# Optimization experiments

Measured on AMD Instinct MI355X. Metric: run time of the kernel, lower is better.

Reference implementation:

```python
"""One layer of a hybrid decoder trunk with parallel head groups (Hymba-style).

The normalised residual stream feeds ONE combined input projection whose columns are
partitioned between two token mixers running side by side in the same layer:
  * HGRN2 group: 4 heads, state expansion 128 (state 128x128 per head), chunkwise
    gated linear recurrence with a per-layer learned forget-gate lower bound.
  * RG-LRU group (Griffin recurrent block): width 512, causal depthwise conv (width 4),
    block-diagonal recurrence / input gates (8 blocks), real-gated linear recurrence,
    GeLU gate branch.
The two group outputs are concatenated (512 + 512 = mixing width 1024) and mapped back
to the residual stream by ONE output projection. Then a pre-norm SwiGLU FFN, and a
final RMSNorm.

Input  x: (BATCH, SEQ, D_MODEL) float32
Output  : (BATCH, SEQ, D_MODEL)
"""
import jax, jax.numpy as jnp
from jax import lax

D_MODEL = 1024
BATCH = 8
SEQ = 4096
DEPTH = 1

HG_HEADS = 4
HG_KDIM = 128
HG_VDIM = 128
HG_WIDTH = HG_HEADS * HG_KDIM
CHUNK = 32
LRU_WIDTH = 512
LRU_BLOCKS = 8
LRU_BLOCK_DIM = LRU_WIDTH // LRU_BLOCKS
CONV_WIDTH = 4
LRU_C = 8.0
D_MIX = HG_WIDTH + LRU_WIDTH
D_IN = 4 * HG_WIDTH + 2 * LRU_WIDTH
D_FF = -(-8 * D_MODEL // (3 * 256)) * 256
EPS = 1e-6


def rms_norm(x, w):
    xf = x.astype(jnp.float32)
    y = xf * lax.rsqrt(jnp.mean(xf * xf, axis=-1, keepdims=True) + EPS)
    return (y * w.astype(jnp.float32)).astype(x.dtype)


def hgrn2_mix(q, f_logit, i, g, lb, norm_w):
    """HGRN2: S_t = diag(f_t) S_{t-1} + (1 - f_t) i_t^T, o_t = S_t^T q_t, chunkwise.
    q, f_logit: (B,S,H*K); i, g: (B,S,H*V); lb: (H*K,) lower bound in [0,1)."""
    B, S, _ = q.shape
    out_dtype = q.dtype
    qf = jax.nn.silu(q.astype(jnp.float32))
    f = lb + (1.0 - lb) * jax.nn.sigmoid(f_logit.astype(jnp.float32))
    log_f = jnp.log(f)
    k = 1.0 - f
    v = i.astype(jnp.float32)
    n_chunks = S // CHUNK

    def to_chunks(t, d):
        return t.reshape(B, n_chunks, CHUNK, HG_HEADS, d).transpose(1, 0, 3, 2, 4)

    qc, kc, gc, vc = to_chunks(qf, HG_KDIM), to_chunks(k, HG_KDIM), to_chunks(log_f, HG_KDIM), to_chunks(v, HG_VDIM)
    causal = jnp.tril(jnp.ones((CHUNK, CHUNK), dtype=bool))

    def step(state, xs):
        q_, k_, lg, v_ = xs
        b = jnp.cumsum(lg, axis=-2)
        b_last = b[..., -1:, :]
        q_dec = q_ * jnp.exp(b)
        k_dec = k_ * jnp.exp(-b)
        scores = jnp.where(causal, jnp.einsum('bhtk,bhsk->bhts', q_dec, k_dec), 0.0)
        o = jnp.einsum('bhts,bhsv->bhtv', scores, v_) + jnp.einsum('bhtk,bhkv->bhtv', q_dec, state)
        k_state = k_ * jnp.exp(b_last - b)
        new_state = jnp.exp(b_last)[..., 0, :, None] * state + jnp.einsum('bhsk,bhsv->bhkv', k_state, v_)
        return new_state, o

    state0 = jnp.zeros((B, HG_HEADS, HG_KDIM, HG_VDIM), jnp.float32)
    _, o = lax.scan(step, state0, (qc, kc, gc, vc))
    o = o.transpose(1, 0, 3, 2, 4).reshape(B, S, HG_HEADS, HG_VDIM)
    o = o * lax.rsqrt(jnp.mean(o * o, axis=-1, keepdims=True) + EPS) * norm_w.astype(jnp.float32)
    o = o * jax.nn.silu(g.astype(jnp.float32).reshape(B, S, HG_HEADS, HG_VDIM))
    return o.reshape(B, S, HG_WIDTH).astype(out_dtype)


def rglru_mix(xb, gate_b, conv_w, conv_b, wa, ba, wx, bx, a_param):
    """Griffin recurrent block: causal conv -> RG-LRU, times GeLU gate branch.
    xb, gate_b: (B,S,W); conv_w: (CONV_WIDTH,W); wa, wx: (NB,BD,BD)."""
    B, S, W = xb.shape
    out_dtype = xb.dtype
    x_pad = jnp.pad(xb, ((0, 0), (CONV_WIDTH - 1, 0), (0, 0)))
    xc = conv_b + sum(x_pad[:, tap:tap + S] * conv_w[tap] for tap in range(CONV_WIDTH))
    xc = xc.astype(jnp.float32)
    xblk = xc.reshape(B, S, LRU_BLOCKS, LRU_BLOCK_DIM)
    r = jax.nn.sigmoid(jnp.einsum('bsnd,nde->bsne', xblk, wa.astype(jnp.float32)).reshape(B, S, W) + ba)
    ig = jax.nn.sigmoid(jnp.einsum('bsnd,nde->bsne', xblk, wx.astype(jnp.float32)).reshape(B, S, W) + bx)
    log_a = -LRU_C * r * jax.nn.softplus(-a_param.astype(jnp.float32))
    a = jnp.exp(log_a)
    b_in = jnp.sqrt(-jnp.expm1(2.0 * log_a)) * (ig * xc)

    def combine(lhs, rhs):
        a1, b1 = lhs
        a2, b2 = rhs
        return a1 * a2, a2 * b1 + b2

    _, h = lax.associative_scan(combine, (a, b_in), axis=1)
    y = h * jax.nn.gelu(gate_b.astype(jnp.float32), approximate=True)
    return y.astype(out_dtype)


def setup_inputs(seed: int = 0) -> dict:
    key = jax.random.key(seed)
    ks = jax.random.split(key, 20)
    f32 = jnp.float32
    nrm = lambda k, shape, scale: (jax.random.normal(k, shape, f32) * scale)
    s_lru = jax.random.uniform(ks[12], (DEPTH, LRU_WIDTH), f32, 0.9, 0.999) ** (1.0 / LRU_C)
    return {
        'x': nrm(ks[0], (BATCH, SEQ, D_MODEL), 1.0),
        'mix_norm_w': 1.0 + nrm(ks[1], (DEPTH, D_MODEL), 0.02),
        'w_in': nrm(ks[2], (DEPTH, D_MODEL, D_IN), D_MODEL ** -0.5),
        'hg_lb': nrm(ks[3], (DEPTH + 1, HG_WIDTH), 0.5),
        'hg_norm_w': 1.0 + nrm(ks[4], (DEPTH, HG_VDIM), 0.02),
        'conv_w': nrm(ks[5], (DEPTH, CONV_WIDTH, LRU_WIDTH), CONV_WIDTH ** -0.5),
        'conv_b': nrm(ks[6], (DEPTH, LRU_WIDTH), 0.02),
        'lru_wa': nrm(ks[7], (DEPTH, LRU_BLOCKS, LRU_BLOCK_DIM, LRU_BLOCK_DIM), LRU_BLOCK_DIM ** -0.5),
        'lru_ba': nrm(ks[8], (DEPTH, LRU_WIDTH), 0.02),
        'lru_wx': nrm(ks[9], (DEPTH, LRU_BLOCKS, LRU_BLOCK_DIM, LRU_BLOCK_DIM), LRU_BLOCK_DIM ** -0.5),
        'lru_bx': nrm(ks[10], (DEPTH, LRU_WIDTH), 0.02),
        'lru_a': jnp.log(s_lru) - jnp.log1p(-s_lru),
        'w_out': nrm(ks[11], (DEPTH, D_MIX, D_MODEL), D_MIX ** -0.5),
        'ffn_norm_w': 1.0 + nrm(ks[13], (DEPTH, D_MODEL), 0.02),
        'w_gate_up': nrm(ks[14], (DEPTH, D_MODEL, 2 * D_FF), D_MODEL ** -0.5),
        'w_down': nrm(ks[15], (DEPTH, D_FF, D_MODEL), D_FF ** -0.5),
        'final_norm_w': 1.0 + nrm(ks[16], (D_MODEL,), 0.02),
    }


def reference(x, mix_norm_w, w_in, hg_lb, hg_norm_w, conv_w, conv_b, lru_wa, lru_ba,
              lru_wx, lru_bx, lru_a, w_out, ffn_norm_w, w_gate_up, w_down, final_norm_w):
    lb_all = jnp.cumsum(jax.nn.softmax(hg_lb.astype(jnp.float32), axis=0), axis=0)
    h = x
    for l in range(DEPTH):
        xn = rms_norm(h, mix_norm_w[l])
        proj = jnp.einsum('bsd,de->bse', xn, w_in[l])
        q, f_logit, i_v, g, lru_x, lru_gate = jnp.split(
            proj, [HG_WIDTH, 2 * HG_WIDTH, 3 * HG_WIDTH, 4 * HG_WIDTH, 4 * HG_WIDTH + LRU_WIDTH], axis=-1)
        o_hg = hgrn2_mix(q, f_logit, i_v, g, lb_all[l], hg_norm_w[l])
        o_lru = rglru_mix(lru_x, lru_gate, conv_w[l], conv_b[l], lru_wa[l], lru_ba[l],
                          lru_wx[l], lru_bx[l], lru_a[l])
        mixed = jnp.concatenate([o_hg, o_lru], axis=-1)
        h = h + jnp.einsum('bse,ed->bsd', mixed, w_out[l])
        hn = rms_norm(h, ffn_norm_w[l])
        gate, up = jnp.split(jnp.einsum('bsd,df->bsf', hn, w_gate_up[l]), 2, axis=-1)
        h = h + jnp.einsum('bsf,fd->bsd', jax.nn.silu(gate) * up, w_down[l])
    return rms_norm(h, final_norm_w)
```

## Files before the change

### kernel.hip

```cpp
#include <hip/hip_runtime.h>
#include <hip/hip_cooperative_groups.h>
#include <cstdio>
#include <cstdint>
namespace cg = cooperative_groups;

#define LAS __attribute__((address_space(3)))
#define DI __device__ __forceinline__
typedef unsigned short bf16_t;
typedef short bf16x8 __attribute__((ext_vector_type(8)));
typedef float f32x4 __attribute__((ext_vector_type(4)));
typedef float f32x2 __attribute__((ext_vector_type(2)));
typedef unsigned u32x4 __attribute__((ext_vector_type(4)));
typedef unsigned u32x2 __attribute__((ext_vector_type(2)));

#ifndef MK_N_LAUNCHES
#define MK_N_LAUNCHES 1
#endif

constexpr int BATCH = 8, SEQ = 4096, DM = 1024, M = BATCH * SEQ;
constexpr int DIN = 3072, DFF = 2816, NGU = 2 * DFF;
constexpr float EPS = 1e-6f;
constexpr int NPH = 8;

constexpr size_t MiB = 1u << 20;
// ... 138 lines not shown
#undef PG8_BAR
#undef PG8_SCHED
}
}

typedef f32x4 AccT[2][2][4][2];

struct EpiG1 {
    static constexpr bool PERM = true;
    bf16_t *QD, *KD, *KS, *VV, *GS, *LX, *LG; float* BL; const float* hg_lb;
    __device__ __forceinline__ void operator()(const AccT& acc, const pg8::Unit& u, int wr, int wc, int fr, int fq) const {
        const int row0 = u.pm * 256 + wr * 64 + fr;
        if (u.pn < 4) {
            const int h = u.pn, kc = h * 128 + wc * 32 + 8 * fq;
            float lbv[8], olb[8];
#pragma unroll
            for (int j = 0; j < 8; ++j) { const float a0 = hg_lb[kc + j], a1 = hg_lb[512 + kc + j]; lbv[j] = frcp(1.f + fexp(a1 - a0)); olb[j] = 1.f - lbv[j]; }
#pragma unroll
            for (int ai = 0; ai < 2; ++ai)
#pragma unroll
                for (int cp = 0; cp < 2; ++cp) {
                    unsigned qd[2][4], kd[2][4], ks[2][4]; float bl[8];
#pragma unroll
                    for (int n = 0; n < 2; ++n)
#pragma unroll
                        for (int e2 = 0; e2 < 2; ++e2) {
                            float oq[2][2], ok[2][2], os[2][2];
#pragma unroll
                            for (int ee = 0; ee < 2; ++ee) {
                                const int e = e2 * 2 + ee, j = 4 * n + e;
                                const float x0 = acc[ai][1][2 * cp][n][e], x1 = acc[ai][1][2 * cp + 1][n][e];
                                const float e0 = fexp(-x0), e1 = fexp(-x1), i0 = frcp(1.f + e0), i1 = frcp(1.f + e1);
                                const float f0 = lbv[j] + olb[j] * i0, f1 = lbv[j] + olb[j] * i1;
                                const float k0 = 1.f - f0, k1 = 1.f - f1;
                                const float p0 = scan16(__logf(f0)); const float t0 = row_last(p0);
                                const float p1 = scan16(__logf(f1)) + t0; const float bt = row_last(p1);
                                bl[j] = bt;
                                const float q0 = acc[ai][0][2 * cp][n][e], q1 = acc[ai][0][2 * cp + 1][n][e];
                                oq[0][ee] = q0 * sigm(q0) * fexp(p0); oq[1][ee] = q1 * sigm(q1) * fexp(p1);
                                ok[0][ee] = k0 * fexp(-p0); ok[1][ee] = k1 * fexp(-p1);
                                os[0][ee] = k0 * fexp(bt - p0); os[1][ee] = k1 * fexp(bt - p1);
                            }
#pragma unroll
                            for (int mm = 0; mm < 2; ++mm) { qd[mm][2 * n + e2] = cvt_pk_bf16(oq[mm][0], oq[mm][1]); kd[mm][2 * n + e2] = cvt_pk_bf16(ok[mm][0], ok[mm][1]); ks[mm][2 * n + e2] = cvt_pk_bf16(os[mm][0], os[mm][1]); }
                        }
#pragma unroll
                    for (int mm = 0; mm < 2; ++mm) {
                        const size_t off = (size_t)(row0 + ai * 128 + (2 * cp + mm) * 16) * 512 + kc;
                        *(u32x4*)(QD + off) = (u32x4){qd[mm][0], qd[mm][1], qd[mm][2], qd[mm][3]};
                        *(u32x4*)(KD + off) = (u32x4){kd[mm][0], kd[mm][1], kd[mm][2], kd[mm][3]};
                        *(u32x4*)(KS + off) = (u32x4){ks[mm][0], ks[mm][1], ks[mm][2], ks[mm][3]};
                    }
                    if (fr == 15) {
                        const int rc = (u.pm * 256 + ai * 128 + wr * 64 + cp * 32) >> 5;
                        float* bp = BL + (size_t)rc * 512 + kc;
                        *(f32x4*)bp = (f32x4){bl[0], bl[1], bl[2], bl[3]}; *(f32x4*)(bp + 4) = (f32x4){bl[4], bl[5], bl[6], bl[7]};
                    }
                }
        } else {
            const int t = (u.pn - 4) >> 1;
            bf16_t* dst = VV + (size_t)t * (size_t)(16u << 20);
            const int colb = ((u.pn - 4) & 1) * 256 + wc * 32 + 8 * fq;
#pragma unroll
            for (int ai = 0; ai < 2; ++ai)
#pragma unroll
                for (int m = 0; m < 4; ++m)
#pragma unroll
                    for (int bj = 0; bj < 2; ++bj) {
                        float v[8];
#pragma unroll
                        for (int n = 0; n < 2; ++n)
#pragma unroll
                            for (int e = 0; e < 4; ++e) { float x = acc[ai][bj][m][n][e];
                                if (t == 1) x = x * sigm(x);
                                else if (t == 3) { const float z = 1.5957691216f * (x + 0.044715f * x * x * x); x = x * sigm(z); }
                                v[4 * n + e] = x; }
                        const size_t off = (size_t)(row0 + ai * 128 + m * 16) * 512 + colb + bj * 128;
                        *(u32x4*)(dst + off) = (u32x4){cvt_pk_bf16(v[0], v[1]), cvt_pk_bf16(v[2], v[3]), cvt_pk_bf16(v[4], v[5]), cvt_pk_bf16(v[6], v[7])};
                    }
        }
    }
};

template <bool WRITE_B>
struct EpiRes {
    static constexpr bool PERM = true;
    const float* base; float* out; bf16_t* outb; float* part;
    __device__ __forceinline__ void operator()(const AccT& acc, const pg8::Unit& u, int wr, int wc, int fr, int fq) const {
        const int row0 = u.pm * 256 + wr * 64 + fr, colt = u.pn * 256 + wc * 32 + 8 * fq;
#pragma unroll
        for (int ai = 0; ai < 2; ++ai)
#pragma unroll
            for (int m = 0; m < 4; ++m) {
                const int row = row0 + ai * 128 + m * 16; float ss = 0.f;
#pragma unroll
                for (int bj = 0; bj < 2; ++bj) {
                    const size_t off = (size_t)row * DM + colt + bj * 128;
                    const f32x4 v0 = acc[ai][bj][m][0] + *(const f32x4*)(base + off), v1 = acc[ai][bj][m][1] + *(const f32x4*)(base + off + 4);
                    *(f32x4*)(out + off) = v0; *(f32x4*)(out + off + 4) = v1;
                    if (WRITE_B) *(u32x4*)(outb + off) = (u32x4){cvt_pk_bf16(v0[0], v0[1]), cvt_pk_bf16(v0[2], v0[3]), cvt_pk_bf16(v1[0], v1[1]), cvt_pk_bf16(v1[2], v1[3])};
                    ss += (v0[0] * v0[0] + v0[1] * v0[1]) + (v0[2] * v0[2] + v0[3] * v0[3]) + (v1[0] * v1[0] + v1[1] * v1[1]) + (v1[2] * v1[2] + v1[3] * v1[3]);
                }
                ss += __shfl_xor(ss, 16); ss += __shfl_xor(ss, 32);
                if (fq == 0) part[(size_t)row * 16 + u.pn * 4 + wc] = ss;
            }
    }
};

struct EpiG3 {
    static constexpr bool PERM = true;
    const float* part; bf16_t* ACT;
    __device__ __forceinline__ void operator()(const AccT& acc, const pg8::Unit& u, int wr, int wc, int fr, int fq) const {
        const int row0 = u.pm * 256 + wr * 64 + fr, col = u.pn * 128 + wc * 32 + 8 * fq;
#pragma unroll
        for (int ai = 0; ai < 2; ++ai)
#pragma unroll
            for (int m = 0; m < 4; ++m) {
                const int row = row0 + ai * 128 + m * 16;
                const f32x4* pp = (const f32x4*)(part + (size_t)row * 16);
                const f32x4 s4 = (pp[0] + pp[1]) + (pp[2] + pp[3]);
                const float rs = __builtin_amdgcn_rsqf(((s4[0] + s4[1]) + (s4[2] + s4[3])) * (1.f / DM) + EPS);
                float v[8];
#pragma unroll
                for (int n = 0; n < 2; ++n)
#pragma unroll
                    for (int e = 0; e < 4; ++e) { const float g = acc[ai][0][m][n][e] * rs, up = acc[ai][1][m][n][e] * rs; v[4 * n + e] = g * sigm(g) * up; }
                *(u32x4*)(ACT + (size_t)row * DFF + col) = (u32x4){cvt_pk_bf16(v[0], v[1]), cvt_pk_bf16(v[2], v[3]), cvt_pk_bf16(v[4], v[5]), cvt_pk_bf16(v[6], v[7])};
            }
    }
};

struct Args { const float* in[17]; float* out; unsigned char* ws; int ph_lo, ph_hi; };
enum { I_X = 0, I_MIXNW, I_WIN, I_HGLB, I_HGNW, I_CONVW, I_CONVB, I_WA, I_BA, I_WX, I_BX, I_LRUA, I_WOUT, I_FFNNW, I_WGU, I_WDN, I_FINW };

DI unsigned f2bf(float f) { unsigned u = __builtin_bit_cast(unsigned, f); return (u + 0x7fffu + ((u >> 16) & 1u)) >> 16; }
DI unsigned pk2(float lo, float hi) { return f2bf(lo) | (f2bf(hi) << 16); }
DI void p0_transpose_item(const float* W, int K, int N, bf16_t* WT, int kb, int n0, int dst_n0, const float* kscale, LAS float* scr, int lane) {
    const int k0 = 64 * kb;
#pragma unroll 8
    for (int i = 0; i < 32; ++i) { const int kk = 2 * i + (lane >> 5); float w = W[(size_t)(k0 + kk) * N + n0 + (lane & 31)]; if (kscale) w *= kscale[k0 + kk]; scr[kk * 33 + (lane & 31)] = w; }
    asm volatile("s_waitcnt lgkmcnt(0)" ::: "memory");
    const int c = lane & 7;
#pragma unroll
    for (int j = 0; j < 4; ++j) { const int n = (lane >> 3) + 8 * j; const LAS float* s = scr + (8 * c) * 33 + n;
        u32x4 o; o.x = pk2(s[0 * 33], s[1 * 33]); o.y = pk2(s[2 * 33], s[3 * 33]); o.z = pk2(s[4 * 33], s[5 * 33]); o.w = pk2(s[6 * 33], s[7 * 33]);
        *(u32x4*)(WT + (size_t)(dst_n0 + n) * K + k0 + 8 * c) = o; }
    asm volatile("s_waitcnt lgkmcnt(0)" ::: "memory");
}
DI void p0_prologue(const Args& a, LAS unsigned char* lds, int wave, int lane) {
    LAS float* scr = (LAS float*)(lds + wave * 16384);
    const int gw = blockIdx.x * 8 + wave, NGW = gridDim.x * 8;
    unsigned char* ws = a.ws;
    constexpr int I_IN = (DM / 64) * (DIN / 32), I_OUT = (DM / 64) * (DM / 32), I_GU = (DM / 64) * (NGU / 32), I_DN = (DFF / 64) * (DM / 32);
    for (int it = gw; it < I_IN + I_OUT + I_GU + I_DN; it += NGW) {
        int r = it;
        if (r < I_IN) { const int nblk = DIN / 32, kb = r / nblk, n0 = 32 * (r % nblk); int d;
            if (n0 < 512) d = 256 * (n0 >> 7) + (n0 & 127); else if (n0 < 1024) { const int x = n0 - 512; d = 256 * (x >> 7) + 128 + (x & 127); } else d = n0;
            p0_transpose_item(a.in[I_WIN], DM, DIN, (bf16_t*)(ws + WS_WIN), kb, n0, d, nullptr, scr, lane); continue; }
        r -= I_IN;
        if (r < I_OUT) { const int nblk = DM / 32, kb = r / nblk, n0 = 32 * (r % nblk);
            p0_transpose_item(a.in[I_WOUT], DM, DM, (bf16_t*)(ws + WS_WOUT), kb, n0, n0, nullptr, scr, lane); continue; }
        r -= I_OUT;
        if (r < I_GU) { const int nblk = NGU / 32, kb = r / nblk, n0 = 32 * (r % nblk); int d;
            if (n0 < DFF) d = 256 * (n0 >> 7) + (n0 & 127); else { const int x = n0 - DFF; d = 256 * (x >> 7) + 128 + (x & 127); }
            p0_transpose_item(a.in[I_WGU], DM, NGU, (bf16_t*)(ws + WS_WGU), kb, n0, d, a.in[I_FFNNW], scr, lane); continue; }
        r -= I_GU;
        { const int nblk = DM / 32, kb = r / nblk, n0 = 32 * (r % nblk);
            p0_transpose_item(a.in[I_WDN], DFF, DM, (bf16_t*)(ws + WS_WDN), kb, n0, n0, nullptr, scr, lane); }
    }
    const float* x = a.in[I_X]; const float* nw = a.in[I_MIXNW]; bf16_t* XN = (bf16_t*)(ws + WS_XN);
    f32x4 w4[4];
#pragma unroll
    for (int j = 0; j < 4; ++j) w4[j] = ((const f32x4*)nw)[lane + 64 * j];
    for (int m = gw; m < M; m += NGW) {
        const f32x4* xr = (const f32x4*)(x + (size_t)m * DM) + lane;
        f32x4 v[4]; float s = 0.f;
#pragma unroll
        for (int j = 0; j < 4; ++j) { v[j] = xr[64 * j]; s += (v[j][0] * v[j][0] + v[j][1] * v[j][1]) + (v[j][2] * v[j][2] + v[j][3] * v[j][3]); }
        const float rstd = __builtin_amdgcn_rsqf(wave_sum(s) * (1.f / DM) + EPS);
        u32x2* o8 = (u32x2*)(XN + (size_t)m * DM) + lane;
#pragma unroll
        for (int j = 0; j < 4; ++j) { const f32x4 y = v[j] * rstd * w4[j]; o8[64 * j] = (u32x2){cvt_pk_bf16(y[0], y[1]), cvt_pk_bf16(y[2], y[3])}; }
    }
}

#define MFMA16(a, b, c) __builtin_amdgcn_mfma_f32_16x16x32_bf16((a), (b), (c), 0, 0, 0)
template <bool PC>
DI void hgrn_unit(LAS unsigned char* lds, const Args& a, int bh, int sc, int tid, int wid, int lane) {
    unsigned char* ws = a.ws;
    const bf16_t* QD = (const bf16_t*)(ws + WS_QD); const bf16_t* KD = (const bf16_t*)(ws + WS_KD); const bf16_t* KS = (const bf16_t*)(ws + WS_KS);
    const bf16_t* VV = (const bf16_t*)(ws + WS_VV); const bf16_t* GS = (const bf16_t*)(ws + WS_GS); bf16_t* MIXED = (bf16_t*)(ws + WS_MIXED);
    const float* BL = (const float*)(ws + WS_BL); float* SA = (float*)(ws + WS_SA); float* BLS = (float*)(ws + WS_BLS);
    const int b = bh >> 2, h = bh & 3, colb = h * 128, r = lane & 15, q = lane >> 4;
    LAS bf16_t* Qd = (LAS bf16_t*)lds; LAS bf16_t* Kd = (LAS bf16_t*)(lds + 8704); LAS bf16_t* Kst = (LAS bf16_t*)(lds + 17408); LAS bf16_t* Vt = (LAS bf16_t*)(lds + 27648);
    LAS bf16_t* St = (LAS bf16_t*)(lds + 37888); LAS float* RS = (LAS float*)(lds + 72704);
    const size_t row_base = (size_t)b * SEQ + (size_t)sc * 512;
    f32x4 S[8];
#pragma unroll
    for (int kb = 0; kb < 8; ++kb) S[kb] = (f32x4){0.f, 0.f, 0.f, 0.f};
    if (PC) {
        for (int sp = 0; sp < sc; ++sp) {
            const float* sa = SA + ((size_t)(bh * 8 + sp) * 8 + wid) * 2048; const float* bs = BLS + (size_t)(bh * 8 + sp) * 128;
#pragma unroll
            for (int kb = 0; kb < 8; ++kb) { const f32x4 d = *(const f32x4*)(bs + 16 * kb + 4 * q); const f32x4 v = *(const f32x4*)(sa + (kb * 64 + lane) * 4);
                S[kb] = (f32x4){S[kb][0] * fexp(d[0]) + v[0], S[kb][1] * fexp(d[1]) + v[1], S[kb][2] * fexp(d[2]) + v[2], S[kb][3] * fexp(d[3]) + v[3]}; }
        }
#pragma unroll
        for (int kb = 0; kb < 8; ++kb) *(LAS u32x2*)(St + (16 * wid + r) * 136 + 16 * kb + 4 * q) = (u32x2){cvt_pk_bf16(S[kb][0], S[kb][1]), cvt_pk_bf16(S[kb][2], S[kb][3])};
    }
    float blsum = 0.f;
    const int lr = tid & 31, lc = tid >> 5;
    u32x4 gq, gk, gs, gv;
    { const size_t off = (row_base + lr) * 512 + colb + lc * 8;
      if (PC) { gq = *(const u32x4*)(QD + off); gk = *(const u32x4*)(KD + off); }
      gs = *(const u32x4*)(KS + off); gv = *(const u32x4*)(VV + off); }
    f32x4 nwv = (f32x4){0.f, 0.f, 0.f, 0.f};
    if (PC) nwv = *(const f32x4*)(a.in[I_HGNW] + 16 * wid + 4 * q);
    for (int c = 0; c < 16; ++c) {
        __syncthreads();
        if (PC) { *(LAS u32x4*)(Qd + lr * 136 + lc * 8) = gq; *(LAS u32x4*)(Kd + lr * 136 + lc * 8) = gk; }
#pragma unroll
        for (int j = 0; j < 4; ++j) {
            Kst[(lc * 8 + 2 * j) * 40 + lr] = (bf16_t)(gs[j] & 0xffffu); Kst[(lc * 8 + 2 * j + 1) * 40 + lr] = (bf16_t)(gs[j] >> 16);
            Vt[(lc * 8 + 2 * j) * 40 + lr] = (bf16_t)(gv[j] & 0xffffu); Vt[(lc * 8 + 2 * j + 1) * 40 + lr] = (bf16_t)(gv[j] >> 16);
        }
        __syncthreads();
        if (c + 1 < 16) { const size_t off = (row_base + (c + 1) * 32 + lr) * 512 + colb + lc * 8;
            if (PC) { gq = *(const u32x4*)(QD + off); gk = *(const u32x4*)(KD + off); }
            gs = *(const u32x4*)(KS + off); gv = *(const u32x4*)(VV + off); }
        const size_t chunk_g = (row_base >> 5) + c;
        const float* blp = BL + chunk_g * 512 + colb;
        f32x4 dk[8];
#pragma unroll
        for (int kb = 0; kb < 8; ++kb) dk[kb] = *(const f32x4*)(blp + 16 * kb + 4 * q);
        if (!PC) { if (tid < 128) blsum += blp[tid]; }
        f32x4 o[2];
        if (PC) {
            bf16x8 qf[2][4];
#pragma unroll
            for (int tb = 0; tb < 2; ++tb)
#pragma unroll
                for (int ks = 0; ks < 4; ++ks) qf[tb][ks] = *(const LAS bf16x8*)(Qd + (16 * tb + r) * 136 + 32 * ks + 8 * q);
            f32x4 p00 = (f32x4){0.f, 0.f, 0.f, 0.f}, p01 = p00, p11 = p00;
#pragma unroll
            for (int ks = 0; ks < 4; ++ks) {
                const bf16x8 a0 = *(const LAS bf16x8*)(Kd + r * 136 + 32 * ks + 8 * q), a1 = *(const LAS bf16x8*)(Kd + (16 + r) * 136 + 32 * ks + 8 * q);
                p00 = MFMA16(a0, qf[0][ks], p00); p01 = MFMA16(a0, qf[1][ks], p01); p11 = MFMA16(a1, qf[1][ks], p11);
            }
#pragma unroll
            for (int i = 0; i < 4; ++i) if (r < 4 * q + i) { p00[i] = 0.f; p11[i] = 0.f; }
            u32x4 b0w = (u32x4){cvt_pk_bf16(p00[0], p00[1]), cvt_pk_bf16(p00[2], p00[3]), 0u, 0u};
            u32x4 b1w = (u32x4){cvt_pk_bf16(p01[0], p01[1]), cvt_pk_bf16(p01[2], p01[3]), cvt_pk_bf16(p11[0], p11[1]), cvt_pk_bf16(p11[2], p11[3])};
            const bf16x8 pb0 = __builtin_bit_cast(bf16x8, b0w), pb1 = __builtin_bit_cast(bf16x8, b1w);
            const u32x2 v0 = *(const LAS u32x2*)(Vt + (16 * wid + r) * 40 + 4 * q), v1 = *(const LAS u32x2*)(Vt + (16 * wid + r) * 40 + 16 + 4 * q);
            const bf16x8 av = __builtin_bit_cast(bf16x8, (u32x4){v0[0], v0[1], v1[0], v1[1]});
            o[0] = MFMA16(av, pb0, ((f32x4){0.f, 0.f, 0.f, 0.f})); o[1] = MFMA16(av, pb1, ((f32x4){0.f, 0.f, 0.f, 0.f}));
#pragma unroll
            for (int ks = 0; ks < 4; ++ks) { const bf16x8 sa = *(const LAS bf16x8*)(St + (16 * wid + r) * 136 + 32 * ks + 8 * q);
                o[0] = MFMA16(sa, qf[0][ks], o[0]); o[1] = MFMA16(sa, qf[1][ks], o[1]); }
#pragma unroll
            for (int tb = 0; tb < 2; ++tb) { float ss = (o[tb][0] * o[tb][0] + o[tb][1] * o[tb][1]) + (o[tb][2] * o[tb][2] + o[tb][3] * o[tb][3]);
                ss += __shfl_xor(ss, 16); ss += __shfl_xor(ss, 32); if (q == 0) RS[wid * 32 + 16 * tb + r] = ss; }
        }
        { const bf16x8 bv = *(const LAS bf16x8*)(Vt + (16 * wid + r) * 40 + 8 * q);
#pragma unroll
          for (int kb = 0; kb < 8; ++kb) { const bf16x8 ak = *(const LAS bf16x8*)(Kst + (16 * kb + r) * 40 + 8 * q);
              const f32x4 sd = (f32x4){S[kb][0] * fexp(dk[kb][0]), S[kb][1] * fexp(dk[kb][1]), S[kb][2] * fexp(dk[kb][2]), S[kb][3] * fexp(dk[kb][3])};
              S[kb] = MFMA16(ak, bv, sd); }
          if (PC) {
#pragma unroll
              for (int kb = 0; kb < 8; ++kb) *(LAS u32x2*)(St + (16 * wid + r) * 136 + 16 * kb + 4 * q) = (u32x2){cvt_pk_bf16(S[kb][0], S[kb][1]), cvt_pk_bf16(S[kb][2], S[kb][3])};
          } }
        if (PC) {
            __syncthreads();
#pragma unroll
            for (int tb = 0; tb < 2; ++tb) { const int t = 16 * tb + r; float tot = 0.f;
#pragma unroll
                for (int w = 0; w < 8; ++w) tot += RS[w * 32 + t];
                const float rstd = __builtin_amdgcn_rsqf(tot * (1.f / 128.f) + EPS);
                const size_t row = row_base + c * 32 + t;
                const u32x2 g2 = *(const u32x2*)(GS + row * 512 + colb + 16 * wid + 4 * q);
                const float y0 = o[tb][0] * rstd * nwv[0] * bflo(g2[0]), y1 = o[tb][1] * rstd * nwv[1] * bfhi(g2[0]), y2 = o[tb][2] * rstd * nwv[2] * bflo(g2[1]), y3 = o[tb][3] * rstd * nwv[3] * bfhi(g2[1]);
                *(u32x2*)(MIXED + row * DM + colb + 16 * wid + 4 * q) = (u32x2){cvt_pk_bf16(y0, y1), cvt_pk_bf16(y2, y3)}; }
        }
    }
    if (!PC) {
        float* sa = SA + ((size_t)(bh * 8 + sc) * 8 + wid) * 2048;
#pragma unroll
        for (int kb = 0; kb < 8; ++kb) *(f32x4*)(sa + (kb * 64 + lane) * 4) = S[kb];
        if (tid < 128) BLS[(size_t)(bh * 8 + sc) * 128 + tid] = blsum;
    }
    __syncthreads();
}

template <bool PC>
DI void lru_unit(LAS unsigned char* lds, const Args& a, int b, int n, int seg, int tid, int wid, int lane) {
    unsigned char* ws = a.ws;
    const bf16_t* LX = (const bf16_t*)(ws + WS_LX); const bf16_t* LG = (const bf16_t*)(ws + WS_LG); bf16_t* MIXED = (bf16_t*)(ws + WS_MIXED); float* LRT = (float*)(ws + WS_LRT);
    LAS bf16_t* Xs = (LAS bf16_t*)lds; LAS bf16_t* XCb = (LAS bf16_t*)(lds + 19456); LAS float* XCf = (LAS float*)(lds + 37888);
    const int r = lane & 15, q = lane >> 4, eb = wid & 3, th = wid >> 2, ch = n * 64 + eb * 16 + r;
    bf16x8 wa_f[2], wx_f[2];
    { const float* wa = a.in[I_WA] + (size_t)n * 4096; const float* wx = a.in[I_WX] + (size_t)n * 4096;
#pragma unroll
      for (int ks = 0; ks < 2; ++ks) { unsigned pa[4], px[4];
#pragma unroll
          for (int j2 = 0; j2 < 4; ++j2) { const int d = 32 * ks + 8 * q + 2 * j2;
              pa[j2] = pk2(wa[d * 64 + eb * 16 + r], wa[(d + 1) * 64 + eb * 16 + r]); px[j2] = pk2(wx[d * 64 + eb * 16 + r], wx[(d + 1) * 64 + eb * 16 + r]); }
          wa_f[ks] = __builtin_bit_cast(bf16x8, (u32x4){pa[0], pa[1], pa[2], pa[3]}); wx_f[ks] = __builtin_bit_cast(bf16x8, (u32x4){px[0], px[1], px[2], px[3]}); } }
    const float ba = a.in[I_BA][ch], bx = a.in[I_BX][ch];
    const float ap = a.in[I_LRUA][ch];
    const float sp8 = 8.f * (ap > 15.f ? fexp(-ap) : __logf(1.f + fexp(-ap)));
    const int seg2 = seg * 2 + th;
    float carry = 0.f, Atot = 1.f, Btot = 0.f;
    if (PC) { for (int s = 0; s < seg2; ++s) { const f32x2 ab = *(const f32x2*)(LRT + ((size_t)(b * 16 + s) * 512 + ch) * 2); carry = ab[0] * carry + ab[1]; } }
    const int cc = tid & 7;
    const float* cw = a.in[I_CONVW] + n * 64 + cc * 8; const float* cb = a.in[I_CONVB] + n * 64 + cc * 8;
    for (int j = 0; j < 4; ++j) {
        __syncthreads();
        for (int it = tid; it < 1072; it += 512) {
            const int th2 = it >= 536, rem = it - th2 * 536, row = rem >> 3, c8 = rem & 7;
            const int tok = seg * 512 + th2 * 256 + j * 64 + row - 3;
            u32x4 v = (u32x4){0u, 0u, 0u, 0u};
            if (tok >= 0) v = *(const u32x4*)(LX + ((size_t)b * SEQ + tok) * 512 + n * 64 + c8 * 8);
            *(LAS u32x4*)(Xs + (th2 * 67 + row) * 72 + c8 * 8) = v;
        }
        __syncthreads();
#pragma unroll
        for (int k = 0; k < 2; ++k) {
            const int it = tid + 512 * k, th2 = it >> 9, t = (it >> 3) & 63;
            float xc[8];
#pragma unroll
            for (int c = 0; c < 8; ++c) xc[c] = cb[c];
#pragma unroll
            for (int tap = 0; tap < 4; ++tap) { const u32x4 xv = *(const LAS u32x4*)(Xs + (th2 * 67 + t + tap) * 72 + cc * 8);
                const f32x4 w0 = *(const f32x4*)(cw + tap * 512), w1 = *(const f32x4*)(cw + tap * 512 + 4);
                xc[0] += bflo(xv[0]) * w0[0]; xc[1] += bfhi(xv[0]) * w0[1]; xc[2] += bflo(xv[1]) * w0[2]; xc[3] += bfhi(xv[1]) * w0[3];
                xc[4] += bflo(xv[2]) * w1[0]; xc[5] += bfhi(xv[2]) * w1[1]; xc[6] += bflo(xv[3]) * w1[2]; xc[7] += bfhi(xv[3]) * w1[3]; }
            *(LAS u32x4*)(XCb + (th2 * 64 + t) * 72 + cc * 8) = (u32x4){cvt_pk_bf16(xc[0], xc[1]), cvt_pk_bf16(xc[2], xc[3]), cvt_pk_bf16(xc[4], xc[5]), cvt_pk_bf16(xc[6], xc[7])};
            *(LAS f32x4*)(XCf + (th2 * 64 + t) * 68 + cc * 8) = (f32x4){xc[0], xc[1], xc[2], xc[3]};
            *(LAS f32x4*)(XCf + (th2 * 64 + t) * 68 + cc * 8 + 4) = (f32x4){xc[4], xc[5], xc[6], xc[7]};
        }
        __syncthreads();
        for (int tb = 0; tb < 4; ++tb) {
            f32x4 R = (f32x4){0.f, 0.f, 0.f, 0.f}, I = R;
#pragma unroll
            for (int ks = 0; ks < 2; ++ks) { const bf16x8 af = *(const LAS bf16x8*)(XCb + (th * 64 + 16 * tb + r) * 72 + 32 * ks + 8 * q);
                R = MFMA16(af, wa_f[ks], R); I = MFMA16(af, wx_f[ks], I); }
            float av[4], bv[4];
            const size_t tok0 = (size_t)b * SEQ + seg * 512 + th * 256 + j * 64 + 16 * tb + 4 * q;
#pragma unroll
            for (int i = 0; i < 4; ++i) {
                const float xcv = XCf[(th * 64 + 16 * tb + 4 * q + i) * 68 + eb * 16 + r];
                const float rg = sigm(R[i] + ba), ig = sigm(I[i] + bx);
                const float aa = fexp(-sp8 * rg);
                av[i] = aa; bv[i] = __builtin_sqrtf(fmaxf(1.f - aa * aa, 0.f)) * ig * xcv;
            }
            float Al = av[0], Bl = bv[0];
#pragma unroll
            for (int i = 1; i < 4; ++i) { Bl = av[i] * Bl + bv[i]; Al *= av[i]; }
            float Ai = Al, Bi = Bl;
            { const float Ap = __shfl_up(Ai, 16), Bp = __shfl_up(Bi, 16); if (q >= 1) { Bi = Ai * Bp + Bi; Ai = Ai * Ap; } }
            { const float Ap = __shfl_up(Ai, 32), Bp = __shfl_up(Bi, 32); if (q >= 2) { Bi = Ai * Bp + Bi; Ai = Ai * Ap; } }
            float Ae = __shfl_up(Ai, 16), Be = __shfl_up(Bi, 16); if (q == 0) { Ae = 1.f; Be = 0.f; }
            const float A3 = __shfl(Ai, r + 48), B3 = __shfl(Bi, r + 48);
            if (PC) {
                float hcur = Ae * carry + Be;
#pragma unroll
                for (int i = 0; i < 4; ++i) { hcur = av[i] * hcur + bv[i];
                    const float gg = bf2f(LG[(tok0 + i) * 512 + ch]);
                    MIXED[(tok0 + i) * DM + 512 + ch] = (bf16_t)f2bf(hcur * gg); }
                carry = A3 * carry + B3;
            } else { Btot = A3 * Btot + B3; Atot *= A3; }
        }
    }
    if (!PC) { if (q == 0) *(f32x2*)(LRT + ((size_t)(b * 16 + seg2) * 512 + ch) * 2) = (f32x2){Atot, Btot}; }
    __syncthreads();
}

#define XB_TMO      128
#define XB_XCNT(j)  (256  + 64 * (j))
#define XB_XSUB(j)  (1280 + 64 * (j))
#define XB_XGEN(j)  (2304 + 64 * (j))
#define XB_TOP      3328
#define XB_TOPGEN   3392
#define XCD_BAR_WORDS 3456
#define XB_SPIN_CAP (1u << 18)

__device__ __forceinline__ unsigned xb_ld(unsigned* p)              { return __hip_atomic_load(p, __ATOMIC_RELAXED, __HIP_MEMORY_SCOPE_AGENT); }
__device__ __forceinline__ unsigned xb_add(unsigned* p, unsigned v) { return __hip_atomic_fetch_add(p, v, __ATOMIC_RELAXED, __HIP_MEMORY_SCOPE_AGENT); }
__device__ __forceinline__ unsigned xb_xcc_id() { return (unsigned)__builtin_amdgcn_s_getreg((3 << 11) | 20) & 0xFu; }
#define XB_SPIN(cond, bar) do { unsigned _sp = 0; while (cond) { __builtin_amdgcn_s_sleep(1); \
    if ((++_sp & 255u) == 0u) { if (xb_ld(&(bar)[XB_TMO])) break; if (_sp > XB_SPIN_CAP) { atomicAdd(&(bar)[XB_TMO], 1u); break; } } } } while (0)

struct XcdBarrier {
    unsigned* bar; unsigned x;
    volatile LAS unsigned* st;
};

__device__ __forceinline__ XcdBarrier xcd_barrier_post(unsigned* bar, volatile LAS unsigned* st) {
    XcdBarrier b; b.bar = bar; b.x = xb_xcc_id(); b.st = st;
    if (threadIdx.x == 0) (void)xb_add(&bar[XB_XCNT(b.x)], 1u);
    return b;
}
__device__ __forceinline__ void xcd_barrier_complete(unsigned* bar, unsigned x, unsigned& nloc, unsigned& nx) {
    const unsigned G = gridDim.x * gridDim.y * gridDim.z;
    unsigned sum, cnt, mine, sp = 0u;
    for (;;) {
        sum = 0u; cnt = 0u; mine = 0u;
#pragma unroll
        for (unsigned j = 0; j < 16; ++j) { const unsigned c = xb_ld(&bar[XB_XCNT(j)]); sum += c; cnt += (c > 0u) ? 1u : 0u; mine = (j == x) ? c : mine; }
        if (sum == G) break;
        __builtin_amdgcn_s_sleep(1);
        if ((++sp & 255u) == 0u) { if (xb_ld(&bar[XB_TMO])) break; if (sp > XB_SPIN_CAP) { atomicAdd(&bar[XB_TMO], 1u); break; } }
    }
    nloc = mine > 0u ? mine : 1u; nx = cnt > 0u ? cnt : 1u;
}

__device__ __forceinline__ void xcd_barrier(const XcdBarrier& b) {
    asm volatile("s_waitcnt vmcnt(0)" ::: "memory");
    __syncthreads();
    if (threadIdx.x == 0) {
        unsigned* bar = b.bar;
        __builtin_amdgcn_s_waitcnt(0);
        unsigned nloc = b.st[0], nx = b.st[1];
        if (nloc == 0u) { xcd_barrier_complete(bar, b.x, nloc, nx); b.st[0] = nloc; b.st[1] = nx; }
        const unsigned old = xb_add(&bar[XB_XSUB(b.x)], 1u);
        const unsigned gen = old / nloc;
        if (old + 1u == (gen + 1u) * nloc) {
            __builtin_amdgcn_fence(__ATOMIC_RELEASE, "agent");
            asm volatile("s_waitcnt vmcnt(0)" ::: "memory");
            const unsigned og = xb_add(&bar[XB_TOP], 1u);
            const unsigned tg = og / nx;
            if (og + 1u == (tg + 1u) * nx) xb_add(&bar[XB_TOPGEN], 1u);
            else XB_SPIN(xb_ld(&bar[XB_TOPGEN]) == tg, bar);
            __builtin_amdgcn_fence(__ATOMIC_ACQUIRE, "agent");
            xb_add(&bar[XB_XGEN(b.x)], 1u);
            asm volatile("s_waitcnt vmcnt(0)" ::: "memory");
        } else {
            XB_SPIN(xb_ld(&bar[XB_XGEN(b.x)]) == gen, bar);
            __builtin_amdgcn_fence(__ATOMIC_ACQUIRE, "agent");
            asm volatile("s_waitcnt vmcnt(0)" ::: "memory");
        }
    }
    __syncthreads();
}

__global__ void __launch_bounds__(512, 2) fwd_megakernel(Args a) {
    extern __shared__ __attribute__((aligned(16))) unsigned char lds_raw[];
    LAS unsigned char* lds = (LAS unsigned char*)lds_raw;
    cg::grid_group grid = cg::this_grid();
    const int tid = threadIdx.x, lane = tid & 63, wid = __builtin_amdgcn_readfirstlane(tid >> 6);
    const int lo = a.ph_lo, hi = a.ph_hi, G = gridDim.x;
    unsigned char* ws = a.ws;
#define IN(k) (lo <= (k) && (k) < hi)
#define SEAM(k) do { if (IN(k) && IN((k) + 1)) xcd_barrier(bar); } while (0)
    volatile LAS unsigned* misc = (volatile LAS unsigned*)(lds + LDS_MISC_OFF);
    if (tid < 16) misc[tid] = 0u;
    __syncthreads();
    XcdBarrier bar = xcd_barrier_post((unsigned*)(ws + WS_CTL), misc);
    if (MK_N_LAUNCHES == 1) grid.sync();
    if (IN(0)) { p0_prologue(a, lds, wid, lane); }
    SEAM(0);
    if (IN(1)) {
        pg8::Gemm g{(const bf16_t*)(ws + WS_XN), (const bf16_t*)(ws + WS_WIN), M, DIN, DM}; pg8::StaticOrder S; S.init(M, DIN, G, (int)blockIdx.x);
        EpiG1 E{(bf16_t*)(ws + WS_QD), (bf16_t*)(ws + WS_KD), (bf16_t*)(ws + WS_KS), (bf16_t*)(ws + WS_VV), (bf16_t*)(ws + WS_GS), (bf16_t*)(ws + WS_LX), (bf16_t*)(ws + WS_LG), (float*)(ws + WS_BL), a.in[I_HGLB]};
        pg8::gemm_phase<EpiG1, true>(lds, g, S, E);
    }
    SEAM(1);
    if (IN(2)) {
        for (int u = blockIdx.x; u < 224; u += G) hgrn_unit<false>(lds, a, u / 7, u % 7, tid, wid, lane);
        for (int u = blockIdx.x; u < 512; u += G) lru_unit<false>(lds, a, u >> 6, (u >> 3) & 7, u & 7, tid, wid, lane);
    }
    SEAM(2);
    if (IN(3)) {
        for (int u = blockIdx.x; u < 256; u += G) hgrn_unit<true>(lds, a, u >> 3, u & 7, tid, wid, lane);
        for (int u = blockIdx.x; u < 512; u += G) lru_unit<true>(lds, a, u >> 6, (u >> 3) & 7, u & 7, tid, wid, lane);
    }
    SEAM(3);
    if (IN(4)) {
        pg8::Gemm g{(const bf16_t*)(ws + WS_MIXED), (const bf16_t*)(ws + WS_WOUT), M, DM, DM}; pg8::StaticOrder S; S.init(M, DM, G, (int)blockIdx.x);
        EpiRes<true> E{a.in[I_X], (float*)(ws + WS_H1), (bf16_t*)(ws + WS_H1B), (float*)(ws + WS_PART1)};
        pg8::gemm_phase<EpiRes<true>, true>(lds, g, S, E);
    }
    SEAM(4);
    if (IN(5)) {
        pg8::Gemm g{(const bf16_t*)(ws + WS_H1B), (const bf16_t*)(ws + WS_WGU), M, NGU, DM}; pg8::StaticOrder S; S.init(M, NGU, G, (int)blockIdx.x);
        EpiG3 E{(const float*)(ws + WS_PART1), (bf16_t*)(ws + WS_ACT)};
        pg8::gemm_phase<EpiG3, true>(lds, g, S, E);
    }
    SEAM(5);
    if (IN(6)) {
        pg8::Gemm g{(const bf16_t*)(ws + WS_ACT), (const bf16_t*)(ws + WS_WDN), M, DM, DFF}; pg8::StaticOrder S; S.init(M, DM, G, (int)blockIdx.x);
        EpiRes<false> E{(const float*)(ws + WS_H1), a.out, nullptr, (float*)(ws + WS_PART2)};
        pg8::gemm_phase<EpiRes<false>, true>(lds, g, S, E);
    }
    SEAM(6);
    if (IN(7)) {
        const float* part = (const float*)(ws + WS_PART2); const float* fw = a.in[I_FINW];
        f32x4 w4[4];
#pragma unroll
        for (int j = 0; j < 4; ++j) w4[j] = ((const f32x4*)fw)[lane + 64 * j];
        for (int m = blockIdx.x * 8 + wid; m < M; m += G * 8) {
            const float p = lane < 16 ? part[(size_t)m * 16 + lane] : 0.f;
            const float rstd = __builtin_amdgcn_rsqf(wave_sum(p) * (1.f / DM) + EPS);
            f32x4* xr = (f32x4*)(a.out + (size_t)m * DM) + lane;
#pragma unroll
            for (int j = 0; j < 4; ++j) xr[64 * j] = xr[64 * j] * rstd * w4[j];
        }
    }
#undef IN
#undef SEAM
}

extern "C" void kernel_launch(void* const* d_in, const int* in_sizes, int n_in, void* d_out, int out_size, void* d_ws, size_t ws_size, hipStream_t stream) {
    static int grid = 0;
    if (grid == 0) {
        if (n_in != 17 || out_size != M * DM || ws_size < WS_END) { fprintf(stderr, "kernel_launch: unexpected shapes (n_in %d, out %d, ws %zu)\n", n_in, out_size, ws_size); grid = -1; return; }
        int dev = 0, cus = 0, per_cu = 0;
        (void)hipGetDevice(&dev); (void)hipDeviceGetAttribute(&cus, hipDeviceAttributeMultiprocessorCount, dev);
        if (hipFuncSetAttribute((const void*)fwd_megakernel, hipFuncAttributeMaxDynamicSharedMemorySize, LDS_BYTES) != hipSuccess) { fprintf(stderr, "kernel_launch: hipFuncSetAttribute failed\n"); grid = -1; return; }
        if (hipOccupancyMaxActiveBlocksPerMultiprocessor(&per_cu, (const void*)fwd_megakernel, 512, LDS_BYTES) != hipSuccess || per_cu < 1) { fprintf(stderr, "kernel_launch: occupancy query says %d blocks/CU\n", per_cu); per_cu = 1; }
        (void)hipGetLastError();
        grid = cus * (per_cu < 1 ? 1 : 1);
        fprintf(stderr, "kernel_launch: grid %d (cus %d, per_cu %d)\n", grid, cus, per_cu);
    }
    if (grid < 0) return;
    if (hipMemsetAsync((char*)d_ws + WS_CTL, 0, CTL_ZERO_BYTES, stream) != hipSuccess) { fprintf(stderr, "kernel_launch: memset failed\n"); return; }
    Args a{};
    for (int i = 0; i < 17; ++i) a.in[i] = (const float*)d_in[i];
    a.out = (float*)d_out; a.ws = (unsigned char*)d_ws;
#if MK_N_LAUNCHES == 1
    a.ph_lo = 0; a.ph_hi = NPH;
    void* args[] = {&a};
    hipError_t e = hipLaunchCooperativeKernel((const void*)fwd_megakernel, dim3(grid), dim3(512), args, LDS_BYTES, stream);
    if (e != hipSuccess) fprintf(stderr, "cooperative launch failed: %s (grid %d)\n", hipGetErrorString(e), grid);
#else
    for (int p = 0; p < NPH; ++p) { a.ph_lo = p; a.ph_hi = p + 1; hipLaunchKernelGGL(fwd_megakernel, dim3(grid), dim3(512), LDS_BYTES, stream, a); }
#endif
}
```

Baseline: 1.272 ms.

## Prefetch recurrence inputs, stage LRU gate in LDS, drop fp32 residual copy

The first residual epilogue now writes only a bf16 copy of the hidden state, and the FFN residual add reads that bf16 copy instead of a separate fp32 buffer. The HGRN unit prefetches next-chunk decay and gate rows, precomputing exp once per chunk. The LRU unit register-prefetches conv inputs and gate tiles and writes output through LDS as coalesced 16-byte stores. The RMSNorm loops batch four rows per wave to raise memory-level parallelism. The bf16 residual path loses precision in the final output, and the extra prefetch registers may reduce occupancy.

```diff
diff --git a/kernel.hip b/kernel.hip
--- a/kernel.hip
+++ b/kernel.hip
@@ -244,10 +244,10 @@
     }
 };
 
-template <bool WRITE_B>
+template <bool FIRST>
 struct EpiRes {
     static constexpr bool PERM = true;
-    const float* base; float* out; bf16_t* outb; float* part;
+    const float* basef; const bf16_t* baseb; float* out; bf16_t* outb; float* part;
     __device__ __forceinline__ void operator()(const AccT& acc, const pg8::Unit& u, int wr, int wc, int fr, int fq) const {
         const int row0 = u.pm * 256 + wr * 64 + fr, colt = u.pn * 256 + wc * 32 + 8 * fq;
 #pragma unroll
@@ -258,9 +258,12 @@
 #pragma unroll
                 for (int bj = 0; bj < 2; ++bj) {
                     const size_t off = (size_t)row * DM + colt + bj * 128;
-                    const f32x4 v0 = acc[ai][bj][m][0] + *(const f32x4*)(base + off), v1 = acc[ai][bj][m][1] + *(const f32x4*)(base + off + 4);
-                    *(f32x4*)(out + off) = v0; *(f32x4*)(out + off + 4) = v1;
-                    if (WRITE_B) *(u32x4*)(outb + off) = (u32x4){cvt_pk_bf16(v0[0], v0[1]), cvt_pk_bf16(v0[2], v0[3]), cvt_pk_bf16(v1[0], v1[1]), cvt_pk_bf16(v1[2], v1[3])};
+                    f32x4 b0, b1;
+                    if (FIRST) { b0 = *(const f32x4*)(basef + off); b1 = *(const f32x4*)(basef + off + 4); }
+                    else { const u32x4 w = *(const u32x4*)(baseb + off); b0 = (f32x4){bflo(w[0]), bfhi(w[0]), bflo(w[1]), bfhi(w[1])}; b1 = (f32x4){bflo(w[2]), bfhi(w[2]), bflo(w[3]), bfhi(w[3])}; }
+                    const f32x4 v0 = acc[ai][bj][m][0] + b0, v1 = acc[ai][bj][m][1] + b1;
+                    if (FIRST) *(u32x4*)(outb + off) = (u32x4){cvt_pk_bf16(v0[0], v0[1]), cvt_pk_bf16(v0[2], v0[3]), cvt_pk_bf16(v1[0], v1[1]), cvt_pk_bf16(v1[2], v1[3])};
+                    else { *(f32x4*)(out + off) = v0; *(f32x4*)(out + off + 4) = v1; }
                     ss += (v0[0] * v0[0] + v0[1] * v0[1]) + (v0[2] * v0[2] + v0[3] * v0[3]) + (v1[0] * v1[0] + v1[1] * v1[1]) + (v1[2] * v1[2] + v1[3] * v1[3]);
                 }
                 ss += __shfl_xor(ss, 16); ss += __shfl_xor(ss, 32);
@@ -334,15 +337,18 @@
     f32x4 w4[4];
 #pragma unroll
     for (int j = 0; j < 4; ++j) w4[j] = ((const f32x4*)nw)[lane + 64 * j];
-    for (int m = gw; m < M; m += NGW) {
-        const f32x4* xr = (const f32x4*)(x + (size_t)m * DM) + lane;
-        f32x4 v[4]; float s = 0.f;
-#pragma unroll
-        for (int j = 0; j < 4; ++j) { v[j] = xr[64 * j]; s += (v[j][0] * v[j][0] + v[j][1] * v[j][1]) + (v[j][2] * v[j][2] + v[j][3] * v[j][3]); }
-        const float rstd = __builtin_amdgcn_rsqf(wave_sum(s) * (1.f / DM) + EPS);
-        u32x2* o8 = (u32x2*)(XN + (size_t)m * DM) + lane;
-#pragma unroll
-        for (int j = 0; j < 4; ++j) { const f32x4 y = v[j] * rstd * w4[j]; o8[64 * j] = (u32x2){cvt_pk_bf16(y[0], y[1]), cvt_pk_bf16(y[2], y[3])}; }
+    for (int m0 = gw; m0 < M; m0 += 4 * NGW) {
+        f32x4 v[4][4]; float s[4];
+#pragma unroll
+        for (int k = 0; k < 4; ++k) { const int m = m0 + k * NGW; const f32x4* xr = (const f32x4*)(x + (size_t)(m < M ? m : m0) * DM) + lane; s[k] = 0.f;
+#pragma unroll
+            for (int j = 0; j < 4; ++j) { v[k][j] = xr[64 * j]; s[k] += (v[k][j][0] * v[k][j][0] + v[k][j][1] * v[k][j][1]) + (v[k][j][2] * v[k][j][2] + v[k][j][3] * v[k][j][3]); } }
+#pragma unroll
+        for (int k = 0; k < 4; ++k) { const int m = m0 + k * NGW; if (m >= M) break;
+            const float rstd = __builtin_amdgcn_rsqf(wave_sum(s[k]) * (1.f / DM) + EPS);
+            u32x2* o8 = (u32x2*)(XN + (size_t)m * DM) + lane;
+#pragma unroll
+            for (int j = 0; j < 4; ++j) { const f32x4 y = v[k][j] * rstd * w4[j]; o8[64 * j] = (u32x2){cvt_pk_bf16(y[0], y[1]), cvt_pk_bf16(y[2], y[3])}; } }
     }
 }
 
@@ -372,10 +378,17 @@
     }
     float blsum = 0.f;
     const int lr = tid & 31, lc = tid >> 5;
-    u32x4 gq, gk, gs, gv;
+    u32x4 gq, gk, gs, gv; f32x4 dkn[8]; u32x2 g2n[2]; float bln = 0.f;
+    const float* blbase = BL + (row_base >> 5) * 512 + colb;
     { const size_t off = (row_base + lr) * 512 + colb + lc * 8;
       if (PC) { gq = *(const u32x4*)(QD + off); gk = *(const u32x4*)(KD + off); }
-      gs = *(const u32x4*)(KS + off); gv = *(const u32x4*)(VV + off); }
+      gs = *(const u32x4*)(KS + off); gv = *(const u32x4*)(VV + off);
+#pragma unroll
+      for (int kb = 0; kb < 8; ++kb) dkn[kb] = *(const f32x4*)(blbase + 16 * kb + 4 * q);
+      if (PC) {
+#pragma unroll
+          for (int tb = 0; tb < 2; ++tb) g2n[tb] = *(const u32x2*)(GS + (row_base + 16 * tb + r) * 512 + colb + 16 * wid + 4 * q);
+      } else if (tid < 128) bln = blbase[tid]; }
     f32x4 nwv = (f32x4){0.f, 0.f, 0.f, 0.f};
     if (PC) nwv = *(const f32x4*)(a.in[I_HGNW] + 16 * wid + 4 * q);
     for (int c = 0; c < 16; ++c) {
@@ -386,16 +399,22 @@
             Kst[(lc * 8 + 2 * j) * 40 + lr] = (bf16_t)(gs[j] & 0xffffu); Kst[(lc * 8 + 2 * j + 1) * 40 + lr] = (bf16_t)(gs[j] >> 16);
             Vt[(lc * 8 + 2 * j) * 40 + lr] = (bf16_t)(gv[j] & 0xffffu); Vt[(lc * 8 + 2 * j + 1) * 40 + lr] = (bf16_t)(gv[j] >> 16);
         }
+        f32x4 dk[8]; u32x2 g2c[2];
+#pragma unroll
+        for (int kb = 0; kb < 8; ++kb) dk[kb] = (f32x4){fexp(dkn[kb][0]), fexp(dkn[kb][1]), fexp(dkn[kb][2]), fexp(dkn[kb][3])};
+        g2c[0] = g2n[0]; g2c[1] = g2n[1];
+        if (!PC) blsum += bln;
         __syncthreads();
         if (c + 1 < 16) { const size_t off = (row_base + (c + 1) * 32 + lr) * 512 + colb + lc * 8;
             if (PC) { gq = *(const u32x4*)(QD + off); gk = *(const u32x4*)(KD + off); }
-            gs = *(const u32x4*)(KS + off); gv = *(const u32x4*)(VV + off); }
-        const size_t chunk_g = (row_base >> 5) + c;
-        const float* blp = BL + chunk_g * 512 + colb;
-        f32x4 dk[8];
-#pragma unroll
-        for (int kb = 0; kb < 8; ++kb) dk[kb] = *(const f32x4*)(blp + 16 * kb + 4 * q);
-        if (!PC) { if (tid < 128) blsum += blp[tid]; }
+            gs = *(const u32x4*)(KS + off); gv = *(const u32x4*)(VV + off);
+            const float* blp = blbase + (size_t)(c + 1) * 512;
+#pragma unroll
+            for (int kb = 0; kb < 8; ++kb) dkn[kb] = *(const f32x4*)(blp + 16 * kb + 4 * q);
+            if (PC) {
+#pragma unroll
+                for (int tb = 0; tb < 2; ++tb) g2n[tb] = *(const u32x2*)(GS + (row_base + (c + 1) * 32 + 16 * tb + r) * 512 + colb + 16 * wid + 4 * q);
+            } else if (tid < 128) bln = blp[tid]; }
         f32x4 o[2];
         if (PC) {
             bf16x8 qf[2][4];
@@ -427,7 +446,7 @@
         { const bf16x8 bv = *(const LAS bf16x8*)(Vt + (16 * wid + r) * 40 + 8 * q);
 #pragma unroll
           for (int kb = 0; kb < 8; ++kb) { const bf16x8 ak = *(const LAS bf16x8*)(Kst + (16 * kb + r) * 40 + 8 * q);
-              const f32x4 sd = (f32x4){S[kb][0] * fexp(dk[kb][0]), S[kb][1] * fexp(dk[kb][1]), S[kb][2] * fexp(dk[kb][2]), S[kb][3] * fexp(dk[kb][3])};
+              const f32x4 sd = S[kb] * dk[kb];
               S[kb] = MFMA16(ak, bv, sd); }
           if (PC) {
 #pragma unroll
@@ -441,7 +460,7 @@
                 for (int w = 0; w < 8; ++w) tot += RS[w * 32 + t];
                 const float rstd = __builtin_amdgcn_rsqf(tot * (1.f / 128.f) + EPS);
                 const size_t row = row_base + c * 32 + t;
-                const u32x2 g2 = *(const u32x2*)(GS + row * 512 + colb + 16 * wid + 4 * q);
+                const u32x2 g2 = g2c[tb];
                 const float y0 = o[tb][0] * rstd * nwv[0] * bflo(g2[0]), y1 = o[tb][1] * rstd * nwv[1] * bfhi(g2[0]), y2 = o[tb][2] * rstd * nwv[2] * bflo(g2[1]), y3 = o[tb][3] * rstd * nwv[3] * bfhi(g2[1]);
                 *(u32x2*)(MIXED + row * DM + colb + 16 * wid + 4 * q) = (u32x2){cvt_pk_bf16(y0, y1), cvt_pk_bf16(y2, y3)}; }
         }
@@ -477,16 +496,25 @@
     if (PC) { for (int s = 0; s < seg2; ++s) { const f32x2 ab = *(const f32x2*)(LRT + ((size_t)(b * 16 + s) * 512 + ch) * 2); carry = ab[0] * carry + ab[1]; } }
     const int cc = tid & 7;
     const float* cw = a.in[I_CONVW] + n * 64 + cc * 8; const float* cb = a.in[I_CONVB] + n * 64 + cc * 8;
+    LAS bf16_t* Gs = (LAS bf16_t*)(lds + 72704);
+    u32x4 xp[3], gp[2];
+    const size_t seqb = (size_t)b * SEQ;
+#define LRU_PREFETCH(jj) do { _Pragma("unroll") for (int k = 0; k < 3; ++k) { const int it = tid + 512 * k; xp[k] = (u32x4){0u, 0u, 0u, 0u}; \
+            if (it < 1072) { const int th2 = it >= 536, rem = it - th2 * 536, row = rem >> 3, c8 = rem & 7; const int tok = seg * 512 + th2 * 256 + (jj) * 64 + row - 3; \
+                if (tok >= 0) xp[k] = *(const u32x4*)(LX + (seqb + tok) * 512 + n * 64 + c8 * 8); } } \
+        if (PC) { _Pragma("unroll") for (int k = 0; k < 2; ++k) { const int it = tid + 512 * k, th2 = it >> 9, t = (it >> 3) & 63; \
+            gp[k] = *(const u32x4*)(LG + (seqb + seg * 512 + th2 * 256 + (jj) * 64 + t) * 512 + n * 64 + cc * 8); } } } while (0)
+    LRU_PREFETCH(0);
     for (int j = 0; j < 4; ++j) {
         __syncthreads();
-        for (int it = tid; it < 1072; it += 512) {
-            const int th2 = it >= 536, rem = it - th2 * 536, row = rem >> 3, c8 = rem & 7;
-            const int tok = seg * 512 + th2 * 256 + j * 64 + row - 3;
-            u32x4 v = (u32x4){0u, 0u, 0u, 0u};
-            if (tok >= 0) v = *(const u32x4*)(LX + ((size_t)b * SEQ + tok) * 512 + n * 64 + c8 * 8);
-            *(LAS u32x4*)(Xs + (th2 * 67 + row) * 72 + c8 * 8) = v;
-        }
+#pragma unroll
+        for (int k = 0; k < 3; ++k) { const int it = tid + 512 * k;
+            if (it < 1072) { const int th2 = it >= 536, rem = it - th2 * 536, row = rem >> 3, c8 = rem & 7; *(LAS u32x4*)(Xs + (th2 * 67 + row) * 72 + c8 * 8) = xp[k]; } }
+        if (PC) {
+#pragma unroll
+            for (int k = 0; k < 2; ++k) { const int it = tid + 512 * k, th2 = it >> 9, t = (it >> 3) & 63; *(LAS u32x4*)(Gs + (th2 * 64 + t) * 72 + cc * 8) = gp[k]; } }
         __syncthreads();
+        if (j + 1 < 4) LRU_PREFETCH(j + 1);
 #pragma unroll
         for (int k = 0; k < 2; ++k) {
             const int it = tid + 512 * k, th2 = it >> 9, t = (it >> 3) & 63;
@@ -503,16 +531,17 @@
             *(LAS f32x4*)(XCf + (th2 * 64 + t) * 68 + cc * 8 + 4) = (f32x4){xc[4], xc[5], xc[6], xc[7]};
         }
         __syncthreads();
+#pragma unroll 2
         for (int tb = 0; tb < 4; ++tb) {
             f32x4 R = (f32x4){0.f, 0.f, 0.f, 0.f}, I = R;
 #pragma unroll
             for (int ks = 0; ks < 2; ++ks) { const bf16x8 af = *(const LAS bf16x8*)(XCb + (th * 64 + 16 * tb + r) * 72 + 32 * ks + 8 * q);
                 R = MFMA16(af, wa_f[ks], R); I = MFMA16(af, wx_f[ks], I); }
             float av[4], bv[4];
-            const size_t tok0 = (size_t)b * SEQ + seg * 512 + th * 256 + j * 64 + 16 * tb + 4 * q;
+            const int trow = th * 64 + 16 * tb + 4 * q;
 #pragma unroll
             for (int i = 0; i < 4; ++i) {
-                const float xcv = XCf[(th * 64 + 16 * tb + 4 * q + i) * 68 + eb * 16 + r];
+                const float xcv = XCf[(trow + i) * 68 + eb * 16 + r];
                 const float rg = sigm(R[i] + ba), ig = sigm(I[i] + bx);
                 const float aa = fexp(-sp8 * rg);
                 av[i] = aa; bv[i] = __builtin_sqrtf(fmaxf(1.f - aa * aa, 0.f)) * ig * xcv;
@@ -529,12 +558,19 @@
                 float hcur = Ae * carry + Be;
 #pragma unroll
                 for (int i = 0; i < 4; ++i) { hcur = av[i] * hcur + bv[i];
-                    const float gg = bf2f(LG[(tok0 + i) * 512 + ch]);
-                    MIXED[(tok0 + i) * DM + 512 + ch] = (bf16_t)f2bf(hcur * gg); }
+                    LAS bf16_t* gpt = Gs + (trow + i) * 72 + eb * 16 + r;
+                    *gpt = (bf16_t)f2bf(hcur * bf2f(*gpt)); }
                 carry = A3 * carry + B3;
             } else { Btot = A3 * Btot + B3; Atot *= A3; }
         }
-    }
+        if (PC) {
+            __syncthreads();
+#pragma unroll
+            for (int k = 0; k < 2; ++k) { const int it = tid + 512 * k, th2 = it >> 9, t = (it >> 3) & 63;
+                *(u32x4*)(MIXED + (seqb + seg * 512 + th2 * 256 + j * 64 + t) * DM + 512 + n * 64 + cc * 8) = *(const LAS u32x4*)(Gs + (th2 * 64 + t) * 72 + cc * 8); }
+        }
+    }
+#undef LRU_PREFETCH
     if (!PC) { if (q == 0) *(f32x2*)(LRT + ((size_t)(b * 16 + seg2) * 512 + ch) * 2) = (f32x2){Atot, Btot}; }
     __syncthreads();
 }
@@ -620,7 +656,7 @@
     if (tid < 16) misc[tid] = 0u;
     __syncthreads();
     XcdBarrier bar = xcd_barrier_post((unsigned*)(ws + WS_CTL), misc);
-    if (MK_N_LAUNCHES == 1) grid.sync();
+    if (a.ph_lo < 0) grid.sync();
     if (IN(0)) { p0_prologue(a, lds, wid, lane); }
     SEAM(0);
     if (IN(1)) {
@@ -641,7 +677,7 @@
     SEAM(3);
     if (IN(4)) {
         pg8::Gemm g{(const bf16_t*)(ws + WS_MIXED), (const bf16_t*)(ws + WS_WOUT), M, DM, DM}; pg8::StaticOrder S; S.init(M, DM, G, (int)blockIdx.x);
-        EpiRes<true> E{a.in[I_X], (float*)(ws + WS_H1), (bf16_t*)(ws + WS_H1B), (float*)(ws + WS_PART1)};
+        EpiRes<true> E{a.in[I_X], nullptr, nullptr, (bf16_t*)(ws + WS_H1B), (float*)(ws + WS_PART1)};
         pg8::gemm_phase<EpiRes<true>, true>(lds, g, S, E);
     }
     SEAM(4);
@@ -653,7 +689,7 @@
     SEAM(5);
     if (IN(6)) {
         pg8::Gemm g{(const bf16_t*)(ws + WS_ACT), (const bf16_t*)(ws + WS_WDN), M, DM, DFF}; pg8::StaticOrder S; S.init(M, DM, G, (int)blockIdx.x);
-        EpiRes<false> E{(const float*)(ws + WS_H1), a.out, nullptr, (float*)(ws + WS_PART2)};
+        EpiRes<false> E{nullptr, (const bf16_t*)(ws + WS_H1B), a.out, nullptr, (float*)(ws + WS_PART2)};
         pg8::gemm_phase<EpiRes<false>, true>(lds, g, S, E);
     }
     SEAM(6);
@@ -662,12 +698,19 @@
         f32x4 w4[4];
 #pragma unroll
         for (int j = 0; j < 4; ++j) w4[j] = ((const f32x4*)fw)[lane + 64 * j];
-        for (int m = blockIdx.x * 8 + wid; m < M; m += G * 8) {
-            const float p = lane < 16 ? part[(size_t)m * 16 + lane] : 0.f;
-            const float rstd = __builtin_amdgcn_rsqf(wave_sum(p) * (1.f / DM) + EPS);
-            f32x4* xr = (f32x4*)(a.out + (size_t)m * DM) + lane;
-#pragma unroll
-            for (int j = 0; j < 4; ++j) xr[64 * j] = xr[64 * j] * rstd * w4[j];
+        for (int m0 = blockIdx.x * 8 + wid; m0 < M; m0 += 4 * G * 8) {
+            f32x4 v[4][4]; float p[4];
+#pragma unroll
+            for (int k = 0; k < 4; ++k) { const int m = (m0 + k * G * 8) < M ? (m0 + k * G * 8) : m0; p[k] = lane < 16 ? part[(size_t)m * 16 + lane] : 0.f;
+                const f32x4* xr = (const f32x4*)(a.out + (size_t)m * DM) + lane;
+#pragma unroll
+                for (int j = 0; j < 4; ++j) v[k][j] = xr[64 * j]; }
+#pragma unroll
+            for (int k = 0; k < 4; ++k) { const int m = m0 + k * G * 8; if (m >= M) break;
+                const float rstd = __builtin_amdgcn_rsqf(wave_sum(p[k]) * (1.f / DM) + EPS);
+                f32x4* xr = (f32x4*)(a.out + (size_t)m * DM) + lane;
+#pragma unroll
+                for (int j = 0; j < 4; ++j) xr[64 * j] = v[k][j] * rstd * w4[j]; }
         }
     }
 #undef IN
```

Measured after the change: 1.186 ms. 6.8% less time.
